# Kernel optimization log

Measured on AMD Instinct MI355X. Metric: run time of the kernel, lower is better.

## Reference

```python
"""Hybrid bidirectional encoder trunk with parallel head groups (Hymba-style).

Two consecutive layers are applied, with the same parameter arrays, to two request groups:
  x_prompt (BATCH, SEQ, D_MODEL), c_prompt (BATCH, D_MODEL)      -> y_prompt (BATCH, SEQ, D_MODEL)
  x_sample (DEC_BATCH, DEC_SEQ, D_MODEL), c_sample (DEC_BATCH, D_MODEL) -> y_sample (DEC_BATCH, DEC_SEQ, D_MODEL)
Each layer: adaLN-modulated RMSNorm -> one combined input projection whose columns are
partitioned among four parallel mixers (bidirectional chunked GLA, FNet Fourier mixing,
GQA with QK-RMSNorm and 2-D axial rotary, chunked gMLP spatial gating) plus a SiLU gate
path -> concat -> one output projection -> post RMSNorm -> gated residual add.
"""
import jax, jax.numpy as jnp
from jax import lax
import numpy as np

D_MODEL = 1024
BATCH = 4
SEQ = 4096
DEPTH = 2
DEC_BATCH = 2
DEC_SEQ = 8192

GRID_W = 64
A_HEADS = 4
A_DK = 32
A_DV = 64
A_W = A_HEADS * A_DV
A_KW = A_HEADS * A_DK
GLA_RANK = 16
GLA_GATE_NORM = 16.0
GLA_CHUNK = 64
B_GROUPS = 4
B_GC = 64
B_W = B_GROUPS * B_GC
C_HEADS = 8
C_KV = 2
C_HD = 64
C_W = C_HEADS * C_HD
C_KVW = C_KV * C_HD
Q_BLOCK = 128
ROPE_AXIS_DIM = C_HD // 2
ROPE_THETA = 10000.0
D_GROUPS = 4
D_GC = 64
D_W = D_GROUPS * D_GC
SGU_CHUNK = 128
D_MIX = A_W + B_W + C_W + D_W
IN_SPLITS = (A_KW, A_KW, A_W, 2 * GLA_RANK, B_W, C_W, C_KVW, C_KVW, D_W, D_W, D_MIX)
D_IN = 2 * A_KW + A_W + 2 * GLA_RANK + B_W + C_W + 2 * C_KVW + 2 * D_W + D_MIX
EPS = 1e-6


def rms_norm(x, g):
    xf = x.astype(jnp.float32)
    y = xf * lax.rsqrt(jnp.mean(xf * xf, axis=-1, keepdims=True) + EPS)
    return (y * g.astype(jnp.float32)).astype(x.dtype)


def gla_chunked(q, k, v, g, strict):
    """Chunked gated linear attention over positions (one direction).
    q, k, g: (B, N, H, dk); v: (B, N, H, dv); g = log forget gates (<= 0).
    o_t = sum_{s<=t (s<t if strict)} (q_t * prod_{r=s+1..t} a_r) . k_s  v_s
    """
    bsz, n, h, dk = q.shape
    dv = v.shape[-1]
    nc = n // GLA_CHUNK

    def chunks(t):
        return t.astype(jnp.float32).reshape(bsz, nc, GLA_CHUNK, h, t.shape[-1]).transpose(1, 0, 3, 2, 4)

    qc, kc, vc, gc = chunks(q), chunks(k), chunks(v), chunks(g)
    mask = jnp.tril(jnp.ones((GLA_CHUNK, GLA_CHUNK), dtype=bool), k=-1 if strict else 0)

    def step(state, inp):
        qi, ki, vi, gi = inp
        b = jnp.cumsum(gi, axis=-2)
        inter = jnp.einsum('bhtd,bhdv->bhtv', qi * jnp.exp(b), state)
        diff = b[:, :, :, None, :] - b[:, :, None, :, :]
        decay = jnp.exp(jnp.where(mask[:, :, None], diff, -jnp.inf))
        scores = jnp.einsum('bhtd,bhsd,bhtsd->bhts', qi, ki, decay)
        intra = jnp.einsum('bhts,bhsv->bhtv', scores, vi)
        b_last = b[:, :, -1:, :]
        state = jnp.exp(b_last[:, :, 0, :])[..., None] * state + jnp.einsum(
            'bhsd,bhsv->bhdv', ki * jnp.exp(b_last - b), vi)
        return state, inter + intra

    state0 = jnp.zeros((bsz, h, dk, dv), jnp.float32)
    _, out = lax.scan(step, state0, (qc, kc, vc, gc))
    return out.transpose(1, 0, 3, 2, 4).reshape(bsz, n, h, dv)


def gla_branch(q, k, v, lr, wg2_f, bg_f, wg2_b, bg_b, onorm_g):
    bsz, n, _ = q.shape
    q = q.reshape(bsz, n, A_HEADS, A_DK) * (A_DK ** -0.5)
    k = k.reshape(bsz, n, A_HEADS, A_DK)
    v = v.reshape(bsz, n, A_HEADS, A_DV)
    lr_f, lr_b = jnp.split(lr, 2, axis=-1)

    def log_gate(lr_d, w2, b2):
        logits = (lr_d @ w2 + b2).astype(jnp.float32)
        return (jax.nn.log_sigmoid(logits) / GLA_GATE_NORM).reshape(bsz, n, A_HEADS, A_DK)

    o_f = gla_chunked(q, k, v, log_gate(lr_f, wg2_f, bg_f), strict=False)
    flip = lambda t: jnp.flip(t, axis=1)
    o_b = flip(gla_chunked(flip(q), flip(k), flip(v), flip(log_gate(lr_b, wg2_b, bg_b)), strict=True))
    o = rms_norm(o_f + o_b, onorm_g)
    return o.reshape(bsz, n, A_W).astype(v.dtype)


def fnet_branch(u, fnet_w):
    bsz, n, _ = u.shape
    uf = u.astype(jnp.float32).reshape(bsz, n, B_GROUPS, B_GC)
    mixed = jnp.real(jnp.fft.fft2(uf, axes=(1, 3), norm="ortho"))
    return mixed.reshape(bsz, n, B_W).astype(u.dtype) @ fnet_w


def axial_rope_angles(n_tokens):
    rows = n_tokens // GRID_W
    row = jnp.repeat(jnp.arange(rows, dtype=jnp.float32), GRID_W)
    col = jnp.tile(jnp.arange(GRID_W, dtype=jnp.float32), rows)
    freqs = ROPE_THETA ** (-jnp.arange(0, ROPE_AXIS_DIM, 2, dtype=jnp.float32) / ROPE_AXIS_DIM)
    ang = jnp.concatenate([row[:, None] * freqs, col[:, None] * freqs], axis=-1)
    return jnp.cos(ang), jnp.sin(ang)


def apply_rope(x, cos, sin):
    xf = x.astype(jnp.float32).reshape(*x.shape[:-1], C_HD // 2, 2)
    x0, x1 = xf[..., 0], xf[..., 1]
    c = cos[None, :, None, :]
    s = sin[None, :, None, :]
    out = jnp.stack([x0 * c - x1 * s, x0 * s + x1 * c], axis=-1).reshape(x.shape)
    return out.astype(x.dtype)


def attention_branch(q, k, v, qn_g, kn_g):
    bsz, n, _ = q.shape
    nb = n // Q_BLOCK
    grp = C_HEADS // C_KV
    q = rms_norm(q.reshape(bsz, n, C_HEADS, C_HD), qn_g)
    k = rms_norm(k.reshape(bsz, n, C_KV, C_HD), kn_g)
    v = v.reshape(bsz, n, C_KV, C_HD)
    cos, sin = axial_rope_angles(n)
    q = apply_rope(q, cos, sin)
    k = apply_rope(k, cos, sin)
    qb = q.reshape(bsz, nb, Q_BLOCK, C_KV, grp, C_HD).transpose(1, 0, 3, 4, 2, 5)
    kt = k.transpose(0, 2, 1, 3)
    vt = v.transpose(0, 2, 1, 3)
    scale = C_HD ** -0.5

    def attend_block(qblk):
        s = jnp.einsum('bkgqd,bksd->bkgqs', qblk, kt).astype(jnp.float32) * scale
        p = jax.nn.softmax(s, axis=-1)
        return jnp.einsum('bkgqs,bksd->bkgqd', p.astype(vt.dtype), vt)

    o = lax.map(attend_block, qb)
    return o.transpose(1, 0, 4, 2, 3, 5).reshape(bsz, n, C_W)


def sgu_branch(u, v, norm_g, w_s, b_s):
    bsz, n, _ = u.shape
    nch = n // SGU_CHUNK
    vn = rms_norm(v, norm_g).reshape(bsz, nch, SGU_CHUNK, D_GROUPS, D_GC)
    mixed = jnp.einsum('gts,bnsgc->bntgc', w_s, vn) + b_s.T[None, None, :, :, None]
    return u * mixed.reshape(bsz, n, D_W)


def hybrid_layer(x, c, ada_w, ada_b, pre_g, post_g, w_in, gla_wg2_f, gla_bg_f, gla_wg2_b, gla_bg_b,
                 gla_onorm_g, fnet_w, q_norm_g, k_norm_g, sgu_norm_g, sgu_w, sgu_b, w_out):
    shift, scale, gate = jnp.split(jax.nn.silu(c) @ ada_w + ada_b, 3, axis=-1)
    h = rms_norm(x, pre_g) * (1 + scale[:, None, :]) + shift[:, None, :]
    proj = h @ w_in
    splits = [int(i) for i in np.cumsum(IN_SPLITS)[:-1]]
    a_q, a_k, a_v, a_lr, b_u, c_q, c_k, c_v, d_u, d_v, z = jnp.split(proj, splits, axis=-1)
    out_a = gla_branch(a_q, a_k, a_v, a_lr, gla_wg2_f, gla_bg_f, gla_wg2_b, gla_bg_b, gla_onorm_g)
    out_b = fnet_branch(b_u, fnet_w)
    out_c = attention_branch(c_q, c_k, c_v, q_norm_g, k_norm_g)
    out_d = sgu_branch(d_u, d_v, sgu_norm_g, sgu_w, sgu_b)
    mixed = jnp.concatenate([out_a, out_b, out_c, out_d], axis=-1) * jax.nn.silu(z)
    y = rms_norm(mixed @ w_out, post_g)
    return x + gate[:, None, :] * y


def setup_inputs(seed: int = 0) -> dict:
    key = jax.random.key(seed)
    ks = jax.random.split(key, 21)
    f32 = jnp.float32
    nrm = lambda k, shape, s: jax.random.normal(k, shape, f32) * s
    return {
        "x_prompt": nrm(ks[0], (BATCH, SEQ, D_MODEL), 1.0),
        "x_sample": nrm(ks[1], (DEC_BATCH, DEC_SEQ, D_MODEL), 1.0),
        "c_prompt": nrm(ks[2], (BATCH, D_MODEL), 1.0),
        "c_sample": nrm(ks[3], (DEC_BATCH, D_MODEL), 1.0),
        "ada_w": nrm(ks[4], (DEPTH, D_MODEL, 3 * D_MODEL), 0.5 * D_MODEL ** -0.5),
        "ada_b": nrm(ks[5], (DEPTH, 3 * D_MODEL), 0.02),
        "norm_pre_g": 1.0 + nrm(ks[6], (DEPTH, D_MODEL), 0.02),
        "norm_post_g": 1.0 + nrm(ks[7], (DEPTH, D_MODEL), 0.02),
        "w_in": nrm(ks[8], (DEPTH, D_MODEL, D_IN), D_MODEL ** -0.5),
        "gla_wg2_f": nrm(ks[9], (DEPTH, GLA_RANK, A_KW), GLA_RANK ** -0.5),
        "gla_bg_f": nrm(ks[10], (DEPTH, A_KW), 0.1),
        "gla_wg2_b": nrm(ks[11], (DEPTH, GLA_RANK, A_KW), GLA_RANK ** -0.5),
        "gla_bg_b": nrm(ks[12], (DEPTH, A_KW), 0.1),
        "gla_onorm_g": 1.0 + nrm(ks[13], (DEPTH, A_DV), 0.02),
        "fnet_w": nrm(ks[14], (DEPTH, B_W, B_W), B_W ** -0.5),
        "q_norm_g": 1.0 + nrm(ks[15], (DEPTH, C_HD), 0.02),
        "k_norm_g": 1.0 + nrm(ks[16], (DEPTH, C_HD), 0.02),
        "sgu_norm_g": 1.0 + nrm(ks[17], (DEPTH, D_W), 0.02),
        "sgu_w": nrm(ks[18], (DEPTH, D_GROUPS, SGU_CHUNK, SGU_CHUNK), SGU_CHUNK ** -0.5),
        "sgu_b": 1.0 + nrm(ks[19], (DEPTH, D_GROUPS, SGU_CHUNK), 0.02),
        "w_out": nrm(ks[20], (DEPTH, D_MIX, D_MODEL), D_MIX ** -0.5),
    }


def reference(x_prompt, x_sample, c_prompt, c_sample, ada_w, ada_b, norm_pre_g, norm_post_g, w_in,
              gla_wg2_f, gla_bg_f, gla_wg2_b, gla_bg_b, gla_onorm_g, fnet_w, q_norm_g, k_norm_g,
              sgu_norm_g, sgu_w, sgu_b, w_out):
    y_prompt = x_prompt
    y_sample = x_sample
    for l in range(DEPTH):
        layer_params = (ada_w[l], ada_b[l], norm_pre_g[l], norm_post_g[l], w_in[l],
                        gla_wg2_f[l], gla_bg_f[l], gla_wg2_b[l], gla_bg_b[l], gla_onorm_g[l],
                        fnet_w[l], q_norm_g[l], k_norm_g[l], sgu_norm_g[l], sgu_w[l], sgu_b[l], w_out[l])
        y_prompt = hybrid_layer(y_prompt, c_prompt, *layer_params)
        y_sample = hybrid_layer(y_sample, c_sample, *layer_params)
    return (y_prompt, y_sample)
```

## Files before the change

kernel.hip:

```cpp
#include <hip/hip_runtime.h>
#include <hip/hip_cooperative_groups.h>
#include <cstdio>
#include <cstdint>
namespace cg = cooperative_groups;
__device__ __forceinline__ int otid() { int t = threadIdx.x; asm volatile("" : "+v"(t)); return t; }
namespace pg8 {
#define PG8_LAS __attribute__((address_space(3)))
typedef unsigned short bf16_t;
typedef short bf16x8 __attribute__((ext_vector_type(8)));
typedef float f32x4 __attribute__((ext_vector_type(4)));
typedef unsigned u32x4 __attribute__((ext_vector_type(4)));
constexpr int BM = 256, BK = 64, HALF = 128, HTB = HALF * BK * 2  , STAGE_BYTES = 8 * HTB, NXCD = 8, WGM = 8;

__host__ __device__ __forceinline__ int lds_byte(int r, int c) { const int st = (r >> 4) * 2 + (c >> 5), rr = r & 15, cc = c & 31, ob = rr * 64 + cc * 2; return st * 1024 + (ob ^ (((ob >> 9) & 1) << 5)); }
__host__ __device__ __forceinline__ void stage_rc(int b, int& R, int& C) { const int st = b / 1024, sb = b % 1024, swz = sb ^ (((sb >> 9) & 1) << 5); R = (st >> 1) * 16 + swz / 64; C = (st & 1) * 32 + (swz % 64) / 2; }
__host__ __device__ __forceinline__ int perm32(int rho) { const int n = rho >> 4, i = rho & 15; return 8 * (i >> 2) + 4 * n + (i & 3); }

struct Unit { int pm, pn; };
struct Gemm { const bf16_t* A; const bf16_t* Bt; int M, N, K, lda, ldb; };

struct StaticOrder {
    int nM, nN, nwg, G, c;
    __host__ __device__ void init(int M, int N, int G_, int c_) { nM = M / BM; nN = N / BM; nwg = nM * nN; G = G_; c = c_; }
    __host__ __device__ bool next(int i, Unit& u) const {
// ... 348 lines not shown
    STEP(pB0,pB1,pA0,pA1,t,(t+3<NT),(t+1<NT),(t+1<NT));       ENDW(t);   RESC(); ROT();
    STEP(pA0,pA1,pB0,pB1,t+1,(t+4<NT),(t+2<NT),(t+2<NT));     ENDW(t+1); RESC(); ROT();
  }
  STEP(pB0,pB1,pA0,pA1,NT-1,false,false,false); RESC();
  { float sacc=pB0[0]+pB0[1]; _Pragma("unroll") for(int r=2;r<16;++r)sacc+=pB0[r]; _Pragma("unroll") for(int r=0;r<16;++r)sacc+=pB1[r]; l_reg+=sacc;
    pw0=(u32x4){PKW(pB0,0),PKW(pB0,2),PKW(pB0,4),PKW(pB0,6)};pw1=(u32x4){PKW(pB0,8),PKW(pB0,10),PKW(pB0,12),PKW(pB0,14)};pw2=(u32x4){PKW(pB1,0),PKW(pB1,2),PKW(pB1,4),PKW(pB1,6)};pw3=(u32x4){PKW(pB1,8),PKW(pB1,10),PKW(pB1,12),PKW(pB1,14)};
    SBAR(); pv(o,vb0+sl_cur,PAF(0),PAF(1),PAF(2),PAF(3)); }
  #undef PKW
  #undef PAF
  #undef VFR
  #undef PIN
  #undef MX3
  #undef GAPA
  #undef GAPB
  #undef EX
  #undef VRD
  #undef KRD
  #undef STEP
  #undef ENDW
  {auto rr=__builtin_amdgcn_permlane32_swap(__float_as_uint(l_reg),__float_as_uint(l_reg),false,false);l_reg=__uint_as_float(rr[0])+__uint_as_float(rr[1]);}
  if(hi==0)wsf[32+r32]=l_reg;asm volatile("s_waitcnt lgkmcnt(0)":::"memory");
  float rli[16];
  #pragma unroll
  for(int r=0;r<16;++r)rli[r]=__builtin_amdgcn_rcpf(wsf[32+crow(r,hi)]);
  bf16*Ow=Oblk+(long)wid*QBLK*DM;
  { bf16*stg=(bf16*)(shm+LDS_OST)+wid*2048;
    #pragma unroll
    for(int r=0;r<16;++r){const int orow=crow(r,hi);
      #pragma unroll
      for(int d0=0;d0<2;++d0)stg[orow*64+d0*32+r32]=__float2bfloat16(o[d0][r]*rli[r]);}
    asm volatile("s_waitcnt lgkmcnt(0)":::"memory");
    #pragma unroll
    for(int i=0;i<4;++i){const int row=i*8+(lane>>3),ch=lane&7; const u32x4 v=*(const u32x4*)(stg+row*64+ch*8); const u32x4 z=*(const u32x4*)(Ow+(long)row*DM+ch*8); u32x4 w;
      #pragma unroll
      for(int e=0;e<4;++e){ const float a0=__uint_as_float(v[e]<<16),a1=__uint_as_float(v[e]&0xffff0000u),z0=__uint_as_float(z[e]<<16),z1=__uint_as_float(z[e]&0xffff0000u);
        w[e]=cvtpk_s(a0*z0/(1.f+__expf(-z0)),a1*z1/(1.f+__expf(-z1))); }
      ATTN_STORE16(Ow+(long)row*DM+ch*8,w);} }
  asm volatile("s_waitcnt lgkmcnt(0)\n\ts_barrier":::"memory");
  #undef DMA_K
  #undef DMA_V
  #undef CMASK
  #undef START
  #undef RESC
  #undef ROT
}
constexpr int ATTN_LDS_BYTES=LDS_BYTES;
}
typedef unsigned short u16;
#define LAS __attribute__((address_space(3)))
#define DI __device__ __forceinline__
typedef unsigned v4u __attribute__((ext_vector_type(4)));
typedef unsigned v2u __attribute__((ext_vector_type(2)));
typedef float v4f __attribute__((ext_vector_type(4)));

constexpr int T_TOK = 32768, P1P = 2048, P2P = 1536;
constexpr int P1_Z = 0, P1_Q = 1280, P1_K = 1792, P1_V = 1920;
constexpr int P2_AQ = 0, P2_AK = 128, P2_AV = 256, P2_GF = 512, P2_GB = 640, P2_BU = 768, P2_DU = 1024, P2_DV = 1280, P2_U = 1024;
constexpr size_t MiB = 1u << 20;
constexpr size_t WS_DFT = 256 * 1024, WS_BAR = 512 * 1024, BAR_BYTES = 16384;
constexpr size_t WS_MOD = 0, WS_WIN = 2 * MiB, WS_WOUT = 16 * MiB, WS_WF = 21 * MiB, WS_U0 = 22 * MiB, WS_HB = 86 * MiB, WS_P2 = 150 * MiB, WS_DEC = 246 * MiB, WS_END = 247 * MiB;
constexpr size_t HB_GS = 0, HB_KC = 16 * MiB, HB_VC = 24 * MiB, HB_TP = 32 * MiB;
constexpr int LDS_BYTES = 147456;
constexpr float EPSN = 1e-6f;
constexpr float ATT_C2 = 0.125f * 1.4426950408889634f;

struct Params {
    const float *xp, *xs, *cp, *cs, *ada_w, *ada_b, *pre_g, *post_g, *w_in, *wg2f, *bgf, *wg2b, *bgb, *onorm_g, *fnet_w, *qn_g, *kn_g, *sgu_ng, *sgu_w, *sgu_b, *w_out;
    float* out; unsigned char* ws;
};
typedef const float* cfp;
struct Ctx { float* out; unsigned char* ws; LAS cfp* tab; };

DI float bf2f(u16 v) { return __uint_as_float((unsigned)v << 16); }
DI float bflo(unsigned w) { return __uint_as_float(w << 16); }
DI float bfhi(unsigned w) { return __uint_as_float(w & 0xffff0000u); }
DI unsigned f2bf(float f) { unsigned u = __float_as_uint(f); return (u + 0x7fffu + ((u >> 16) & 1u)) >> 16; }
DI unsigned pk2(float lo, float hi) { return f2bf(lo) | (f2bf(hi) << 16); }
DI float wave_sum(float v) {
#pragma unroll
    for (int o = 1; o < 64; o <<= 1) v += __shfl_xor(v, o);
    return v;
}
using pg8::silu_f;
DI float logsig(float x) { return fminf(x, 0.f) - log1pf(__expf(-fabsf(x))); }
DI void seq_info(int s, int& row0, int& N) { if (s < 4) { row0 = s * 4096; N = 4096; } else { row0 = 16384 + (s - 4) * 8192; N = 8192; } }
DI int row_seq(int r) { return r < 16384 ? (r >> 12) : 4 + ((r - 16384) >> 13); }
DI void unpack8(const v4u r, float (&f)[8]) { f[0] = bflo(r.x); f[1] = bfhi(r.x); f[2] = bflo(r.y); f[3] = bfhi(r.y); f[4] = bflo(r.z); f[5] = bfhi(r.z); f[6] = bflo(r.w); f[7] = bfhi(r.w); }
DI v4u pack8(const float (&f)[8]) { v4u r; r.x = pk2(f[0], f[1]); r.y = pk2(f[2], f[3]); r.z = pk2(f[4], f[5]); r.w = pk2(f[6], f[7]); return r; }
#define LDS_WAIT() asm volatile("s_waitcnt lgkmcnt(0)" ::: "memory")


typedef short bf16x8_t __attribute__((ext_vector_type(8)));
typedef float f32x4_t __attribute__((ext_vector_type(4)));
DI bf16x8_t ldfrag(const LAS u16* base, int pitch, int row0, int k0, int lane) { return *(const LAS bf16x8_t*)(base + (row0 + (lane & 15)) * pitch + k0 + 8 * (lane >> 4)); }
typedef short s16x4_t __attribute__((ext_vector_type(4)));
DI bf16x8_t ldfrag_tr(const LAS u16* base, int pitch, int k0, int n0, int lane) {
    const LAS u16* a0 = base + (k0 + 8 * (lane >> 4) + ((lane & 15) >> 2)) * pitch + n0 + 4 * (lane & 3);
    const s16x4_t lo = __builtin_amdgcn_ds_read_tr16_b64_v4i16((LAS s16x4_t*)a0), hi = __builtin_amdgcn_ds_read_tr16_b64_v4i16((LAS s16x4_t*)(a0 + 4 * pitch));
    return (bf16x8_t){lo[0], lo[1], lo[2], lo[3], hi[0], hi[1], hi[2], hi[3]};
}
#define MFMA16(a, b, c) __builtin_amdgcn_mfma_f32_16x16x32_bf16((a), (b), (c), 0, 0, 0)
DI float wave_prefix(float g, int lane) {
#pragma unroll
    for (int o = 1; o < 64; o <<= 1) { const float t = __shfl_up(g, o); if (lane >= o) g += t; }
    return g; }
DI float wave_suffix(float g, int lane) {
#pragma unroll
    for (int o = 1; o < 64; o <<= 1) { const float t = __shfl_down(g, o); if (lane + o < 64) g += t; }
    return g; }
DI int win_src_col(int j) {
    if (j < 1280) return 2080 + j;
    if (j < 1792) return 800 + (j - 1280);
    if (j < 1920) return 1312 + (j - 1792);
    if (j < 2048) return 1440 + (j - 1920);
    const int q = j - 2048;
    if (q < 512) return q;
    if (q < 768) return -1;
    if (q < 1024) return 544 + (q - 768);
    if (q < 1280) return 1568 + (q - 1024);
    return 1824 + (q - 1280);
}
DI void transpose_item(const float* W, int ldw, int src_n0, int K, u16* WT, int dst_n0, int k0, LAS float* scr, int lane) {
    float tv[32];
#pragma unroll
    for (int i = 0; i < 32; ++i) tv[i] = W[(size_t)(k0 + 2 * i + (lane >> 5)) * ldw + src_n0 + (lane & 31)];
#pragma unroll
    for (int i = 0; i < 32; ++i) scr[(2 * i + (lane >> 5)) * 33 + (lane & 31)] = tv[i];
    LDS_WAIT();
    const int c = lane & 7;
#pragma unroll
    for (int j = 0; j < 4; ++j) { const int n = (lane >> 3) + 8 * j; const LAS float* s = scr + (8 * c) * 33 + n;
        v4u o; o.x = pk2(s[0 * 33], s[1 * 33]); o.y = pk2(s[2 * 33], s[3 * 33]); o.z = pk2(s[4 * 33], s[5 * 33]); o.w = pk2(s[6 * 33], s[7 * 33]);
        *(v4u*)(WT + (size_t)(dst_n0 + n) * K + k0 + 8 * c) = o; }
    LDS_WAIT();
}
DI void phase0(const Ctx& p, LAS unsigned char* L) {
    const int tid = otid(), lane = tid & 63, wave = tid >> 6;
    const int gw = blockIdx.x * 8 + wave, NGW = gridDim.x * 8, gt = blockIdx.x * 512 + tid, NGT = gridDim.x * 512;
    LAS float* scr = (LAS float*)(L + wave * 16384);
    u16* WinT = (u16*)(p.ws + WS_WIN); u16* WoutT = (u16*)(p.ws + WS_WOUT); u16* WfT = (u16*)(p.ws + WS_WF); float* mod = (float*)(p.ws + WS_MOD);
    constexpr int I_IN = 16 * 112, I_OUT = 20 * 32, I_L = I_IN + I_OUT;
    for (int it = gw; it < 2 * I_L; it += NGW) {
        const int l = it / I_L; int r = it % I_L;
        if (r < I_IN) { const int kb = r / 112, nb = r % 112; const int src = win_src_col(nb * 32); if (src < 0) continue;
            transpose_item(p.tab[8] + (size_t)l * 1024 * 3360, 3360, src, 1024, WinT + (size_t)l * 3584 * 1024, nb * 32, kb * 64, scr, lane); }
        else { r -= I_IN; const int kb = r / 32, nb = r % 32;
            transpose_item(p.tab[20] + (size_t)l * 1280 * 1024, 1024, nb * 32, 1280, WoutT + (size_t)l * 1024 * 1280, nb * 32, kb * 64, scr, lane); }
    }
    for (int e = gt; e < 2 * 16 * 1024; e += NGT) { const int l = e >> 14, r = e & 16383, jg = r >> 10, k = r & 1023, dirb = jg >> 3, jj0 = (jg & 7) * 16;
        const float* wi = p.tab[8] + (size_t)l * 1024 * 3360 + (size_t)k * 3360 + 512 + dirb * 16; float wv[16];
#pragma unroll
        for (int r2 = 0; r2 < 16; ++r2) wv[r2] = wi[r2];
        const float* w2 = (dirb ? p.tab[11] : p.tab[9]) + l * 16 * 128 + jj0;
        for (int q = 0; q < 16; ++q) { float a = 0.f;
#pragma unroll
            for (int r2 = 0; r2 < 16; ++r2) a += wv[r2] * w2[r2 * 128 + q];
            WinT[(size_t)l * 3584 * 1024 + (size_t)(2560 + dirb * 128 + jj0 + q) * 1024 + k] = (u16)f2bf(a); } }
    { LAS float* trig = (LAS float*)(L + 126976);
        if (tid < 64) { trig[tid] = cospif((float)tid * (1.f / 32.f)); trig[64 + tid] = sinpif((float)tid * (1.f / 32.f)); }
        __syncthreads();
        for (int e = gt; e < 2 * 256 * 512; e += NGT) { const int l = e >> 17, r = e & 131071, n = r >> 9, kk = r & 511, im = kk >> 8, g = (kk & 255) >> 6, c = kk & 63;
            const float* fw = p.tab[14] + (size_t)l * 65536 + (size_t)(g * 64) * 256 + n; const LAS float* tb = trig + im * 64; float a = 0.f;
#pragma unroll 8
            for (int j2 = 0; j2 < 64; ++j2) a += tb[(j2 * c) & 63] * fw[j2 * 256];
            WfT[(size_t)l * 131072 + n * 512 + kk] = (u16)f2bf(a * 0.125f); } }
    { u16* dft = (u16*)(p.ws + WS_DFT);
        for (int e = gt; e < 4096; e += NGT) { const int k = e >> 6, n = e & 63; const float a = (float)((k * n) & 63) * (1.f / 32.f); dft[e] = (u16)f2bf(cospif(a)); dft[4096 + e] = (u16)f2bf(sinpif(a)); }
// ... 17 lines not shown
        for (int s = 0; s < 6; ++s) atomicAdd(mod + (size_t)(l * 6 + s) * 3072 + j, acc[s]);
    }
}

DI void add_branch(v4f (&v)[4], const u16* urow, const float* gate, const float* pg, int lane) {
    v4f u[4]; float ss = 0.f;
#pragma unroll
    for (int j = 0; j < 4; ++j) { const v2u r = *(const v2u*)(urow + 256 * j + 4 * lane); u[j] = (v4f){bflo(r.x), bfhi(r.x), bflo(r.y), bfhi(r.y)};
        ss += (u[j].x * u[j].x + u[j].y * u[j].y) + (u[j].z * u[j].z + u[j].w * u[j].w); }
    const float rstd = 1.f / sqrtf(wave_sum(ss) * (1.f / 1024.f) + EPSN);
#pragma unroll
    for (int j = 0; j < 4; ++j) { const v4f g = *(const v4f*)(gate + 256 * j + 4 * lane), q = *(const v4f*)(pg + 256 * j + 4 * lane); v[j] += g * (u[j] * rstd * q); }
}
DI void phaseA(const Ctx& p, int l) {
    const int tid = otid(), lane = tid & 63, wave = tid >> 6, gw = blockIdx.x * 8 + wave, NGW = gridDim.x * 8;
    const float* mod = (const float*)(p.ws + WS_MOD); const u16* U0 = (const u16*)(p.ws + WS_U0); u16* HB = (u16*)(p.ws + WS_HB);
    for (int row = gw; row < T_TOK; row += NGW) {
        const int s = row_seq(row);
        const float* xr = row < 16384 ? p.tab[0] + (size_t)row * 1024 : p.tab[1] + (size_t)(row - 16384) * 1024;
        v4f v[4];
#pragma unroll
        for (int j = 0; j < 4; ++j) v[j] = *(const v4f*)(xr + 256 * j + 4 * lane);
        if (l >= 1) add_branch(v, U0 + (size_t)row * 1024, mod + (size_t)(0 * 6 + s) * 3072 + 2048, p.tab[7], lane);
        if (l == 2) { add_branch(v, HB + (size_t)row * 1024, mod + (size_t)(1 * 6 + s) * 3072 + 2048, p.tab[7] + 1024, lane);
            float* o = p.out + (size_t)row * 1024;
#pragma unroll
            for (int j = 0; j < 4; ++j) *(v4f*)(o + 256 * j + 4 * lane) = v[j];
            continue; }
        float ss = 0.f;
#pragma unroll
        for (int j = 0; j < 4; ++j) ss += (v[j].x * v[j].x + v[j].y * v[j].y) + (v[j].z * v[j].z + v[j].w * v[j].w);
        const float rstd = 1.f / sqrtf(wave_sum(ss) * (1.f / 1024.f) + EPSN);
        const float* md = mod + (size_t)(l * 6 + s) * 3072;
#pragma unroll
        for (int j = 0; j < 4; ++j) { const int col = 256 * j + 4 * lane;
            const v4f sh = *(const v4f*)(md + col), scl = *(const v4f*)(md + 1024 + col), g = *(const v4f*)(p.tab[6] + l * 1024 + col);
            const v4f h = v[j] * rstd * g * (scl + 1.f) + sh;
            v2u o; o.x = pk2(h.x, h.y); o.y = pk2(h.z, h.w); *(v2u*)(HB + (size_t)row * 1024 + col) = o; }
    }
}

DI void qk_prep(const Ctx& p, int l) {
    const int tid = otid(), lane = tid & 63, wave = tid >> 6, gw = blockIdx.x * 8 + wave, NGW = gridDim.x * 8;
    u16* P1 = (u16*)p.out; const int i = lane & 31; unsigned* KC = (unsigned*)(p.ws + WS_HB + HB_KC); unsigned* VC = (unsigned*)(p.ws + WS_HB + HB_VC);
    const float freq = exp2f(-(float)(i & 15) * (13.287712379549449f / 16.f));
    const float gk0 = p.tab[16][l * 64 + 2 * i], gk1 = p.tab[16][l * 64 + 2 * i + 1];
    for (int rowb = gw * 4; rowb < T_TOK; rowb += NGW * 4) {
        unsigned wv[4][2];
#pragma unroll
        for (int r = 0; r < 4; ++r) { const unsigned* ptr = (const unsigned*)(P1 + (size_t)(rowb + r) * P1P + P1_Q);
#pragma unroll
            for (int it = 0; it < 2; ++it) wv[r][it] = ptr[(4 + it) * 64 + lane]; }
#pragma unroll
        for (int r = 0; r < 4; ++r) { const int row = rowb + r;
            const int s = row_seq(row); int row0, N; seq_info(s, row0, N); const int pos = row - row0;
            const float coord = (i < 16) ? (float)(pos >> 6) : (float)(pos & 63);
            float sn, cs; sincosf(coord * freq, &sn, &cs);
            unsigned* ptr = (unsigned*)(P1 + (size_t)row * P1P + P1_Q);
            const size_t cidx = ((size_t)row0 * 2 + (size_t)(lane >> 5) * N + pos) * 32 + i;
            { const unsigned w = wv[r][0]; const float x0 = bflo(w), x1 = bfhi(w);
                float ss = x0 * x0 + x1 * x1;
#pragma unroll
                for (int o = 1; o < 32; o <<= 1) ss += __shfl_xor(ss, o);
                const float rstd = 1.f / sqrtf(ss * (1.f / 64.f) + EPSN);
                const float y0 = x0 * rstd * gk0, y1 = x1 * rstd * gk1;
                KC[cidx] = pk2(y0 * cs - y1 * sn, y0 * sn + y1 * cs); }
            VC[cidx] = wv[r][1]; }
    }
}
DI void gla_scan_cols(LAS float* Gf, LAS float* Gb, int lane) {
    LAS float* G = (lane >> 5) ? Gb : Gf; const int d = lane & 31; float v[64];
#pragma unroll
    for (int i = 0; i < 64; ++i) v[i] = G[i * 33 + d];
    if (lane >> 5) {
#pragma unroll
        for (int i = 62; i >= 0; --i) v[i] += v[i + 1];
    } else {
#pragma unroll
        for (int i = 1; i < 64; ++i) v[i] += v[i - 1];
    }
#pragma unroll
    for (int i = 0; i < 64; ++i) G[i * 33 + d] = v[i];
}
struct GLoad { v4u g, k, v; };
DI GLoad gla_local_load(const Ctx& p, int item) {
    const int tid = otid(); const int gc = item >> 2, h = item & 3; const size_t rb = (size_t)gc * 64; const u16* P2 = (const u16*)(p.ws + WS_P2); GLoad r;
    { const int t2 = tid & 255, i = t2 >> 2, c = t2 & 3; const u16* q = P2 + (rb + i) * P2P + h * 32 + c * 8; const int dirb = tid >> 8;
        r.g = *(const v4u*)(q + (dirb ? P2_GB : P2_GF)); r.k = *(const v4u*)(q + P2_AK); }
    { const int i = tid >> 3, c = tid & 7; r.v = *(const v4u*)(P2 + (rb + i) * P2P + P2_AV + h * 64 + c * 8); }
    return r;
}
DI void gla_local_item(const Ctx& p, int l, int item, LAS float* F, const GLoad ld) {
    const int tid = otid(), lane = tid & 63, w = tid >> 6; const int gc = item >> 2, h = item & 3; const size_t rb = (size_t)gc * 64;
    const u16* P2 = (const u16*)(p.ws + WS_P2);
    LAS float* Gf = F; LAS float* Gb = Gf + 2112; LAS float* Kx = Gb + 2112; LAS u16* KDT = (LAS u16*)(Kx + 2112); LAS u16* VT = KDT + 2 * 64 * 40;
    { const int t2 = tid & 255, i = t2 >> 2, c = t2 & 3; const u16* r = P2 + (rb + i) * P2P + h * 32 + c * 8; float f[8];
        const int dirb = tid >> 8; const float* bias = p.tab[dirb ? 12 : 10] + l * 128 + h * 32 + c * 8; LAS float* G = dirb ? Gb : Gf;
        unpack8(ld.g, f);
#pragma unroll
        for (int q = 0; q < 8; ++q) G[i * 33 + c * 8 + q] = logsig(f[q] + bias[q]) * (1.f / 16.f);
        if (!dirb) { unpack8(ld.k, f);
#pragma unroll
            for (int q = 0; q < 8; ++q) Kx[i * 33 + c * 8 + q] = f[q]; } }
    { const int i = tid >> 3, c = tid & 7; *(LAS v4u*)(VT + i * 72 + c * 8) = ld.v; }
    __syncthreads();
    if (w == 0) gla_scan_cols(Gf, Gb, lane);
    __syncthreads();
    u16* GS = (u16*)(p.ws + WS_HB + HB_GS); float* DEC = (float*)(p.ws + WS_DEC); const size_t slot = (size_t)(gc * 4 + h) * 2;
#pragma unroll
    for (int r = 0; r < 8; ++r) { const int e = tid + r * 512, d = e & 31, i = (e >> 5) & 63, dir = e >> 11; const LAS float* G = dir ? Gb : Gf;
        const float bl = G[(dir ? 0 : 63) * 33 + d];
        KDT[(dir * 64 + i) * 40 + d] = (u16)f2bf(Kx[i * 33 + d] * __expf(bl - G[i * 33 + d])); }
    if (tid < 64) { const int dir = tid >> 5, d = tid & 31; DEC[(slot + dir) * 32 + d] = __expf((dir ? Gb : Gf)[(dir ? 0 : 63) * 33 + d]); }
    __syncthreads();
    { const int dir = w >> 2, mt = (w >> 1) & 1;
#pragma unroll
        for (int q = 0; q < 2; ++q) { const int nt = (w & 1) * 2 + q; f32x4_t acc = {0.f, 0.f, 0.f, 0.f};
#pragma unroll
            for (int ks = 0; ks < 2; ++ks) acc = MFMA16(ldfrag_tr(KDT + dir * 64 * 40, 40, ks * 32, mt * 16, lane), ldfrag_tr(VT, 72, ks * 32, nt * 16, lane), acc);
#pragma unroll
            for (int j = 0; j < 4; ++j) GS[(slot + dir) * 2048 + (mt * 16 + 4 * (lane >> 4) + j) * 64 + nt * 16 + (lane & 15)] = (u16)f2bf(acc[j]); } }
    __syncthreads();
}
DI void sgu_item(const Ctx& p, int l, int item, LAS float* F) {
    const int tid = otid(), lane = tid & 63, w = tid >> 6; const int ch = item >> 2, g = item & 3; const size_t rb = (size_t)ch * 128;
    const u16* P2 = (const u16*)(p.ws + WS_P2); u16* P1 = (u16*)p.out;
    LAS float* OUTF = F; LAS u16* WB = (LAS u16*)(F + 128 * 65); LAS u16* VNT = WB + 128 * 136;
    v4u pu[2], pz[2];
#pragma unroll
    for (int r = 0; r < 2; ++r) { const int task = tid + r * 512, t = task >> 3, c8 = (task & 7) * 8; pu[r] = *(const v4u*)(P2 + (rb + t) * P2P + P2_DU + g * 64 + c8); pz[r] = *(const v4u*)(P1 + (rb + t) * P1P + 1024 + g * 64 + c8); }
    { const int row = tid >> 2, qt = tid & 3; const u16* dv = P2 + (rb + row) * P2P + P2_DV; float ss = 0.f; float f[8];
#pragma unroll
        for (int c = 0; c < 8; ++c) { unpack8(*(const v4u*)(dv + qt * 64 + c * 8), f);
#pragma unroll
            for (int q = 0; q < 8; ++q) ss += f[q] * f[q]; }
        ss += __shfl_xor(ss, 1); ss += __shfl_xor(ss, 2);
        const float rstd = 1.f / sqrtf(ss * (1.f / 256.f) + EPSN); const float* ng = p.tab[17] + l * 256 + g * 64 + qt * 16;
#pragma unroll
        for (int c = 0; c < 2; ++c) { unpack8(*(const v4u*)(dv + g * 64 + qt * 16 + c * 8), f);
#pragma unroll
            for (int q = 0; q < 8; ++q) f[q] = f[q] * rstd * ng[c * 8 + q];
            *(LAS v4u*)(VNT + row * 72 + qt * 16 + c * 8) = pack8(f); } }
    { const float* wsrc = p.tab[18] + (size_t)(l * 4 + g) * 16384;
#pragma unroll
        for (int r = 0; r < 8; ++r) { const int idx = tid + r * 512, t = idx >> 5, s4 = (idx & 31) * 4; const v4f v = *(const v4f*)(wsrc + idx * 4);
            v2u o; o.x = pk2(v.x, v.y); o.y = pk2(v.z, v.w); *(LAS v2u*)(WB + t * 136 + s4) = o; } }
    __syncthreads();
    {
#pragma unroll
        for (int nt = 0; nt < 4; ++nt) { f32x4_t acc = {0.f, 0.f, 0.f, 0.f};
#pragma unroll
            for (int ks = 0; ks < 4; ++ks) acc = MFMA16(ldfrag(WB, 136, w * 16, ks * 32, lane), ldfrag_tr(VNT, 72, ks * 32, nt * 16, lane), acc);
#pragma unroll
            for (int j = 0; j < 4; ++j) OUTF[(w * 16 + 4 * (lane >> 4) + j) * 65 + nt * 16 + (lane & 15)] = acc[j]; } }
    __syncthreads();
#pragma unroll
    for (int r = 0; r < 2; ++r) { const int task = tid + r * 512, t = task >> 3, c8 = (task & 7) * 8; float acc[8];
#pragma unroll
        for (int e = 0; e < 8; ++e) acc[e] = OUTF[t * 65 + c8 + e];
        const float bias = p.tab[19][(l * 4 + g) * 128 + t];
        float uu[8], zz[8]; unpack8(pu[r], uu);
        u16* mz = P1 + (rb + t) * P1P + 1024 + g * 64 + c8; unpack8(pz[r], zz);
#pragma unroll
        for (int e = 0; e < 8; ++e) acc[e] = (acc[e] + bias) * uu[e] * silu_f(zz[e]);
        *(v4u*)mz = pack8(acc); }
    __syncthreads();
}
template <int N1> DI void fnet1_body(const Ctx& p, int row0, int N, int n2, int cb, LAS float* F) {
    constexpr int PN = N1 + 8, MT = N1 / 16, NTW = MT;
    const int tid = otid(), lane = tid & 63, w = tid >> 6;
    const u16* P2 = (const u16*)(p.ws + WS_P2); u16* TP = (u16*)(p.ws + WS_HB + HB_TP);
    const u16* Cg = (const u16*)(p.ws + WS_DFT) + (N1 == 64 ? 0 : 8192); const u16* Sg = Cg + N1 * N1;
    LAS float* tw = F; LAS u16* XT = (LAS u16*)(F + 256); LAS u16* FC = XT + N1 * 136; LAS u16* FS = FC + N1 * PN; LAS u16* OUT = FC;
#pragma unroll
    for (int r = 0; r < N1 / 32; ++r) { const int idx = tid + r * 512, n1 = idx >> 4, c = idx & 15; const v4u raw = *(const v4u*)(P2 + (size_t)(row0 + n1 * 64 + n2) * P2P + P2_BU + cb * 128 + c * 8);
        *(LAS v4u*)(XT + n1 * 136 + c * 8) = raw; }
#pragma unroll
    for (int r = 0; r < N1 * N1 / 8 / 512; ++r) { const int idx = tid + r * 512, k1 = idx / (N1 / 8), c = idx % (N1 / 8);
        *(LAS v4u*)(FC + k1 * PN + c * 8) = *(const v4u*)(Cg + k1 * N1 + c * 8); *(LAS v4u*)(FS + k1 * PN + c * 8) = *(const v4u*)(Sg + k1 * N1 + c * 8); }
    if (tid < N1) { const float ph = 2.f * (float)((n2 * tid) & (N - 1)) / (float)N; tw[2 * tid] = cospif(ph); tw[2 * tid + 1] = sinpif(ph); }
    __syncthreads();
    f32x4_t ac[NTW], as[NTW];
#pragma unroll
    for (int q = 0; q < NTW; ++q) { const int id = w + 8 * q, mt = id % MT, nt = id / MT; ac[q] = (f32x4_t){0.f, 0.f, 0.f, 0.f}; as[q] = ac[q];
#pragma unroll
        for (int ks = 0; ks < N1 / 32; ++ks) { const bf16x8_t b = ldfrag_tr(XT, 136, ks * 32, nt * 16, lane);
            ac[q] = MFMA16(ldfrag(FC, PN, mt * 16, ks * 32, lane), b, ac[q]); as[q] = MFMA16(ldfrag(FS, PN, mt * 16, ks * 32, lane), b, as[q]); } }
    __syncthreads();
    const float scale = 1.f / sqrtf((float)N1);
#pragma unroll
    for (int q = 0; q < NTW; ++q) { const int id = w + 8 * q, mt = id % MT, nt = id / MT;
#pragma unroll
        for (int j = 0; j < 4; ++j) { const int k1 = mt * 16 + 4 * (lane >> 4) + j, col = nt * 16 + (lane & 15); const float cw = tw[2 * k1], sw = tw[2 * k1 + 1];
            const float tr = ac[q][j], ti = -as[q][j];
            OUT[k1 * 256 + col] = (u16)f2bf((tr * cw + ti * sw) * scale); OUT[k1 * 256 + 128 + col] = (u16)f2bf((ti * cw - tr * sw) * scale); } }
    __syncthreads();
#pragma unroll
    for (int r = 0; r < N1 / 16; ++r) { const int idx = tid + r * 512, k1 = idx >> 5, c = idx & 31;
        const v4u v = *(const LAS v4u*)(OUT + k1 * 256 + c * 8);
        *(v4u*)(TP + (size_t)(row0 + k1 * 64 + n2) * 512 + (c >> 4) * 256 + cb * 128 + (c & 15) * 8) = v; }
    __syncthreads();
}
DI void fnet1_item(const Ctx& p, int item, LAS float* F) {
    const int s = item >> 7, r = item & 127, n2 = r >> 1, cb = r & 1; int row0, N; seq_info(s, row0, N);
    if (N == 4096) fnet1_body<64>(p, row0, N, n2, cb, F); else fnet1_body<128>(p, row0, N, n2, cb, F);
}
struct F2Load { v4u t[8]; };
DI F2Load fnet2_load(const Ctx& p, int item) {
    const int tid = otid(); int s, k1; if (item < 256) { s = item >> 6; k1 = item & 63; } else { s = 4 + ((item - 256) >> 7); k1 = (item - 256) & 127; }
    int row0, N; seq_info(s, row0, N); const u16* TP = (const u16*)(p.ws + WS_HB + HB_TP); F2Load r;
#pragma unroll
    for (int q = 0; q < 8; ++q) { const int idx = tid + q * 512, n2 = idx >> 6, c = idx & 63; r.t[q] = *(const v4u*)(TP + (size_t)(row0 + k1 * 64 + n2) * 512 + c * 8); }
    return r;
}
DI void fnet2_item(const Ctx& p, int item, LAS float* F, const F2Load ld) {
    const int tid = otid(), lane = tid & 63, w = tid >> 6; int s, k1; if (item < 256) { s = item >> 6; k1 = item & 63; } else { s = 4 + ((item - 256) >> 7); k1 = (item - 256) & 127; }
    int row0, N; seq_info(s, row0, N); const int N1 = N >> 6;
    u16* P2 = (u16*)(p.ws + WS_P2); const u16* TP = (const u16*)(p.ws + WS_HB + HB_TP); const u16* Cg = (const u16*)(p.ws + WS_DFT); const u16* Sg = Cg + 4096;
    LAS u16* BT = (LAS u16*)F; LAS u16* A1 = BT + 128 * 264; LAS u16* A2 = A1 + 64 * 136; LAS u16* OUT = BT;
#pragma unroll
    for (int r = 0; r < 8; ++r) { const int idx = tid + r * 512, n2 = idx >> 6, c = idx & 63; *(LAS v4u*)(BT + ((c >> 5) * 64 + n2) * 264 + (c & 31) * 8) = ld.t[r]; }
    { const int k2 = tid >> 3, c8 = (tid & 7) * 8; const v4u c = *(const v4u*)(Cg + k2 * 64 + c8), sv = *(const v4u*)(Sg + k2 * 64 + c8); const v4u ns = sv ^ (v4u){0x80008000u, 0x80008000u, 0x80008000u, 0x80008000u};
        *(LAS v4u*)(A1 + k2 * 136 + c8) = c; *(LAS v4u*)(A1 + k2 * 136 + 64 + c8) = sv; *(LAS v4u*)(A2 + k2 * 136 + c8) = ns; *(LAS v4u*)(A2 + k2 * 136 + 64 + c8) = c; }
    __syncthreads();
    f32x4_t acc[16]; const LAS u16* Aw = (w < 4) ? A1 : A2; const int mt = w & 3;
#pragma unroll
// ... 115 lines not shown
    unsigned sum, cnt, mine, sp = 0u;
    for (;;) {
        sum = 0u; cnt = 0u; mine = 0u;
#pragma unroll
        for (unsigned j = 0; j < 16; ++j) { const unsigned c = xb_ld(&bar[XB_XCNT(j)]); sum += c; cnt += (c > 0u) ? 1u : 0u; mine = (j == x) ? c : mine; }
        if (sum == G) break;
        __builtin_amdgcn_s_sleep(1);
        if ((++sp & 255u) == 0u) { if (xb_ld(&bar[XB_TMO])) break; if (sp > XB_SPIN_CAP) { atomicAdd(&bar[XB_TMO], 1u); break; } }
    }
    nloc = mine > 0u ? mine : 1u; nx = cnt > 0u ? cnt : 1u;
}

__device__ __forceinline__ void xcd_barrier(const XcdBarrier& b) {
    asm volatile("s_waitcnt vmcnt(0)" ::: "memory");
    __syncthreads();
    if (threadIdx.x == 0) {
        unsigned* bar = b.bar;
        __builtin_amdgcn_s_waitcnt(0);
        unsigned nloc = b.st[0], nx = b.st[1];
        if (nloc == 0u) { xcd_barrier_complete(bar, b.x, nloc, nx); b.st[0] = nloc; b.st[1] = nx; }
        const unsigned old = xb_add(&bar[XB_XSUB(b.x)], 1u);
        const unsigned gen = old / nloc;
        if (old + 1u == (gen + 1u) * nloc) {
            __builtin_amdgcn_fence(__ATOMIC_RELEASE, "agent");
            asm volatile("s_waitcnt vmcnt(0)" ::: "memory");
            const unsigned og = xb_add(&bar[XB_TOP], 1u);
            const unsigned tg = og / nx;
            if (og + 1u == (tg + 1u) * nx) xb_add(&bar[XB_TOPGEN], 1u);
            else XB_SPIN(xb_ld(&bar[XB_TOPGEN]) == tg, bar);
            __builtin_amdgcn_fence(__ATOMIC_ACQUIRE, "agent");
            xb_add(&bar[XB_XGEN(b.x)], 1u);
            asm volatile("s_waitcnt vmcnt(0)" ::: "memory");
        } else {
            XB_SPIN(xb_ld(&bar[XB_XGEN(b.x)]) == gen, bar);
            __builtin_amdgcn_fence(__ATOMIC_ACQUIRE, "agent");
            asm volatile("s_waitcnt vmcnt(0)" ::: "memory");
        }
    }
    __syncthreads();
}


#ifndef GM
#define GM 7
#endif
#ifndef PH
#define PH 1023
#endif
__global__ void __launch_bounds__(512, 2) fwd_kernel(Params kp) {
    extern __shared__ __attribute__((aligned(16))) unsigned char lds[];
    cg::grid_group grid = cg::this_grid();
    LAS unsigned char* L = (LAS unsigned char*)lds; LAS float* F = (LAS float*)lds;
    const int G = gridDim.x, bid = blockIdx.x;
    Ctx p; p.out = kp.out; p.ws = kp.ws; p.tab = (LAS cfp*)(L + 131072);
    if (otid() == 0) { p.tab[0] = kp.xp; p.tab[1] = kp.xs; p.tab[2] = kp.cp; p.tab[3] = kp.cs; p.tab[4] = kp.ada_w; p.tab[5] = kp.ada_b; p.tab[6] = kp.pre_g; p.tab[7] = kp.post_g; p.tab[8] = kp.w_in;
        p.tab[9] = kp.wg2f; p.tab[10] = kp.bgf; p.tab[11] = kp.wg2b; p.tab[12] = kp.bgb; p.tab[13] = kp.onorm_g; p.tab[14] = kp.fnet_w; p.tab[15] = kp.qn_g; p.tab[16] = kp.kn_g; p.tab[17] = kp.sgu_ng;
        p.tab[18] = kp.sgu_w; p.tab[19] = kp.sgu_b; p.tab[20] = kp.w_out; }
    volatile LAS unsigned* bst = (volatile LAS unsigned*)(L + 131072 + 256);
    if (otid() < 4) bst[otid()] = 0u;
    __syncthreads();
    const XcdBarrier xbar = xcd_barrier_post((unsigned*)(p.ws + WS_BAR), bst);
    u16* P1 = (u16*)p.out; u16* P2 = (u16*)(p.ws + WS_P2); u16* HB = (u16*)(p.ws + WS_HB); u16* U0 = (u16*)(p.ws + WS_U0);


#if PH & 1
    phase0(p, L);
#endif
    grid.sync();
    for (int step = 0; step < 12; ++step) {
        const int l = step / 6, ph = step % 6;
        bool do_gemm = false; pg8::Gemm g{nullptr, nullptr, T_TOK, 0, 0, 0, 0}; pg8::EpiX E{0, nullptr, 0, nullptr, 0, 0};
        if (ph == 0) {
#if PH & 2
            phaseA(p, l);
#endif
        } else if (ph == 1) {
            g.A = HB; g.Bt = (const u16*)(p.ws + WS_WIN) + (size_t)l * 3584 * 1024; g.N = 3584; g.K = 1024; g.lda = 1024; g.ldb = 1024;
            E.mode = 0; E.O1 = P1; E.ld1 = P1P; E.O2 = P2; E.ld2 = P2P; do_gemm = true;
        } else if (ph == 2) {
#if PH & 4
            qk_prep(p, l);
#endif
#if PH & 8
            { GLoad nx = gla_local_load(p, bid < 2048 ? bid : 0); for (int it = bid; it < 2048; it += G) { const GLoad cur = nx; if (it + G < 2048) nx = gla_local_load(p, it + G); gla_local_item(p, l, it, F, cur); } }
#endif
#if PH & 16
            for (int it = bid; it < 1024; it += G) sgu_item(p, l, it, F);
#endif
#if PH & 32
            for (int it = bid; it < 768; it += G) fnet1_item(p, it, F);
#endif
        } else if (ph == 3) {
#if PH & 64
            for (int it = bid; it < 192; it += G) gla_scan_item(p, it);
#endif
#if PH & 128
            { F2Load nx = fnet2_load(p, bid < 512 ? bid : 0); for (int it = bid; it < 512; it += G) { const F2Load cur = nx; if (it + G < 512) nx = fnet2_load(p, it + G); fnet2_item(p, it, F, cur); } }
#endif
            __syncthreads();
#ifndef SKIP_ATTN
            for (int u = ((G & 7) == 0 ? (bid & 7) * (G >> 3) + (bid >> 3) : bid); u < 1024; u += G) {
                int s, h, qb;
                if (u < 512) { s = u >> 7; const int r = u & 127; h = r >> 4; qb = r & 15; } else { const int u2 = u - 512; s = 4 + (u2 >> 8); const int r = u2 & 255; h = r >> 5; qb = r & 31; }
                int row0, N; seq_info(s, row0, N);
                const attn_body::bf16* Pb = (const attn_body::bf16*)P1;
                const attn_body::bf16* KCb = (const attn_body::bf16*)(p.ws + WS_HB + HB_KC) + ((size_t)row0 * 2 + (size_t)(h >> 2) * N) * 64;
                const attn_body::bf16* VCb = (const attn_body::bf16*)(p.ws + WS_HB + HB_VC) + ((size_t)row0 * 2 + (size_t)(h >> 2) * N) * 64;
                attn_body::attn_unit<8>(Pb + (size_t)(row0 + qb * 256) * P1P + P1_Q + h * 64, KCb, VCb,
                                        (attn_body::bf16*)P1 + (size_t)(row0 + qb * 256) * P1P + 512 + h * 64, N >> 6, (char*)lds, qb * 256, p.tab[15] + l * 64);
            }
#endif
        } else if (ph == 4) {
#if PH & 256
            if (G == 256) { const int i0 = bid < 128 ? bid * 7 : 896 + (bid - 128) * 9, i1 = i0 + (bid < 128 ? 7 : 9);
                OLoad nx = gla_out_load(p, i0); for (int it = i0; it < i1; ++it) { const OLoad cur = nx; if (it + 1 < i1) nx = gla_out_load(p, it + 1); gla_out_item(p, l, it, F, cur); } }
            else { OLoad nx = gla_out_load(p, bid < 2048 ? bid : 0); for (int it = bid; it < 2048; it += G) { const OLoad cur = nx; if (it + G < 2048) nx = gla_out_load(p, it + G); gla_out_item(p, l, it, F, cur); } }
#endif
            g.A = P2 + P2_U; g.Bt = (const u16*)(p.ws + WS_WF) + (size_t)l * 131072; g.N = 256; g.K = 512; g.lda = P2P; g.ldb = 512;
            E.mode = 2; E.O1 = P1; E.ld1 = P1P; E.col_off = 256; do_gemm = true;
        } else {
            g.A = P1; g.Bt = (const u16*)(p.ws + WS_WOUT) + (size_t)l * 1024 * 1280; g.N = 1024; g.K = 1280; g.lda = P1P; g.ldb = 1280;
            E.mode = 1; E.O1 = (l == 0) ? U0 : HB; E.ld1 = 1024; do_gemm = true;
        }
#if GM
        if (do_gemm) { pg8::StaticOrder S; S.init(T_TOK, g.N, G, bid); pg8::gemm_phase<pg8::EpiX, pg8::StaticOrder, PG8_ALIGN, PG8_SP2>(L, g, S, E); }
#endif
        xcd_barrier(xbar);
    }
#if PH & 2
    phaseA(p, 2);
#endif
}

extern "C" void kernel_launch(void* const* d_in, const int* in_sizes, int n_in, void* d_out, int out_size, void* d_ws, size_t ws_size, hipStream_t stream) {
    static int grid = 0;
    if (grid == 0) {
        if (n_in != 21 || out_size != T_TOK * 1024 || ws_size < WS_END) { fprintf(stderr, "kernel_launch: unexpected sizes n_in %d out %d ws %zu\n", n_in, out_size, ws_size); grid = -1; return; }
        int dev = 0, cus = 0, per_cu = 0;
        (void)hipGetDevice(&dev); (void)hipDeviceGetAttribute(&cus, hipDeviceAttributeMultiprocessorCount, dev);
        if (hipFuncSetAttribute((const void*)fwd_kernel, hipFuncAttributeMaxDynamicSharedMemorySize, LDS_BYTES) != hipSuccess) { fprintf(stderr, "kernel_launch: hipFuncSetAttribute failed\n"); grid = -1; return; }
        if (hipOccupancyMaxActiveBlocksPerMultiprocessor(&per_cu, (const void*)fwd_kernel, 512, LDS_BYTES) != hipSuccess || per_cu < 1) { fprintf(stderr, "kernel_launch: occupancy query gave %d\n", per_cu); per_cu = 1; }
        (void)hipGetLastError();
        grid = cus * 1;
        fprintf(stderr, "kernel_launch: grid %d (per_cu %d) ws %zu\n", grid, per_cu, ws_size);
    }
    if (grid < 0) return;
    Params p{};
    const float** pp = (const float**)&p;
    for (int i = 0; i < 21; ++i) pp[i] = (const float*)d_in[i];
    p.out = (float*)d_out; p.ws = (unsigned char*)d_ws;
    if (hipMemsetAsync((char*)d_ws + WS_MOD, 0, 2 * 6 * 3072 * sizeof(float), stream) != hipSuccess) { fprintf(stderr, "kernel_launch: memset failed\n"); return; }
    if (hipMemsetAsync((char*)d_ws + WS_BAR, 0, BAR_BYTES, stream) != hipSuccess) { fprintf(stderr, "kernel_launch: memset failed\n"); return; }
    void* args[] = {&p};
    hipError_t e = hipLaunchCooperativeKernel((const void*)fwd_kernel, dim3(grid), dim3(512), args, LDS_BYTES, stream);
    if (e != hipSuccess) fprintf(stderr, "cooperative launch failed: %s (grid %d)\n", hipGetErrorString(e), grid);
}
```

Baseline: 2.251 ms.

## Process two GLA heads per work item, reuse staged SGU weights, use fast log

GLA local items now cover two heads per chunk, so there are half as many items, each holding two heads' gates, keys and values in LDS. The scan runs on two waves and the barriers are shared across both heads. SGU items skip re-staging the spatial weight matrix when the grid stride keeps the same group index on a block, which saves repeated fp32-to-bf16 weight conversion. logsig switches from log1pf to __logf(1+x), trading a little accuracy for cheaper math. The costs are higher LDS footprint and register pressure per block, and the weight reuse depends on the block visiting the same group on every iteration.

```diff
diff --git a/kernel.hip b/kernel.hip
--- a/kernel.hip
+++ b/kernel.hip
@@ -454,7 +454,7 @@
     return v;
 }
 using pg8::silu_f;
-DI float logsig(float x) { return fminf(x, 0.f) - log1pf(__expf(-fabsf(x))); }
+DI float logsig(float x) { return fminf(x, 0.f) - __logf(1.f + __expf(-fabsf(x))); }
 DI void seq_info(int s, int& row0, int& N) { if (s < 4) { row0 = s * 4096; N = 4096; } else { row0 = 16384 + (s - 4) * 8192; N = 8192; } }
 DI int row_seq(int r) { return r < 16384 ? (r >> 12) : 4 + ((r - 16384) >> 13); }
 DI void unpack8(const v4u r, float (&f)[8]) { f[0] = bflo(r.x); f[1] = bfhi(r.x); f[2] = bflo(r.y); f[3] = bfhi(r.y); f[4] = bflo(r.z); f[5] = bfhi(r.z); f[6] = bflo(r.w); f[7] = bfhi(r.w); }
@@ -638,38 +638,45 @@
 #pragma unroll
     for (int i = 0; i < 64; ++i) G[i * 33 + d] = v[i];
 }
-struct GLoad { v4u g, k, v; };
+struct GLoad { v4u g[2], k[2], v[2]; };
 DI GLoad gla_local_load(const Ctx& p, int item) {
-    const int tid = otid(); const int gc = item >> 2, h = item & 3; const size_t rb = (size_t)gc * 64; const u16* P2 = (const u16*)(p.ws + WS_P2); GLoad r;
-    { const int t2 = tid & 255, i = t2 >> 2, c = t2 & 3; const u16* q = P2 + (rb + i) * P2P + h * 32 + c * 8; const int dirb = tid >> 8;
-        r.g = *(const v4u*)(q + (dirb ? P2_GB : P2_GF)); r.k = *(const v4u*)(q + P2_AK); }
-    { const int i = tid >> 3, c = tid & 7; r.v = *(const v4u*)(P2 + (rb + i) * P2P + P2_AV + h * 64 + c * 8); }
+    const int tid = otid(); const int gc = item >> 1, hp = item & 1; const size_t rb = (size_t)gc * 64; const u16* P2 = (const u16*)(p.ws + WS_P2); GLoad r;
+#pragma unroll
+    for (int hh = 0; hh < 2; ++hh) { const int h = 2 * hp + hh;
+        { const int t2 = tid & 255, i = t2 >> 2, c = t2 & 3; const u16* q = P2 + (rb + i) * P2P + h * 32 + c * 8; const int dirb = tid >> 8;
+            r.g[hh] = *(const v4u*)(q + (dirb ? P2_GB : P2_GF)); r.k[hh] = *(const v4u*)(q + P2_AK); }
+        { const int i = tid >> 3, c = tid & 7; r.v[hh] = *(const v4u*)(P2 + (rb + i) * P2P + P2_AV + h * 64 + c * 8); } }
     return r;
 }
 DI void gla_local_item(const Ctx& p, int l, int item, LAS float* F, const GLoad ld) {
-    const int tid = otid(), lane = tid & 63, w = tid >> 6; const int gc = item >> 2, h = item & 3; const size_t rb = (size_t)gc * 64;
-    const u16* P2 = (const u16*)(p.ws + WS_P2);
-    LAS float* Gf = F; LAS float* Gb = Gf + 2112; LAS float* Kx = Gb + 2112; LAS u16* KDT = (LAS u16*)(Kx + 2112); LAS u16* VT = KDT + 2 * 64 * 40;
-    { const int t2 = tid & 255, i = t2 >> 2, c = t2 & 3; const u16* r = P2 + (rb + i) * P2P + h * 32 + c * 8; float f[8];
-        const int dirb = tid >> 8; const float* bias = p.tab[dirb ? 12 : 10] + l * 128 + h * 32 + c * 8; LAS float* G = dirb ? Gb : Gf;
-        unpack8(ld.g, f);
-#pragma unroll
-        for (int q = 0; q < 8; ++q) G[i * 33 + c * 8 + q] = logsig(f[q] + bias[q]) * (1.f / 16.f);
-        if (!dirb) { unpack8(ld.k, f);
-#pragma unroll
-            for (int q = 0; q < 8; ++q) Kx[i * 33 + c * 8 + q] = f[q]; } }
-    { const int i = tid >> 3, c = tid & 7; *(LAS v4u*)(VT + i * 72 + c * 8) = ld.v; }
-    __syncthreads();
-    if (w == 0) gla_scan_cols(Gf, Gb, lane);
-    __syncthreads();
-    u16* GS = (u16*)(p.ws + WS_HB + HB_GS); float* DEC = (float*)(p.ws + WS_DEC); const size_t slot = (size_t)(gc * 4 + h) * 2;
-#pragma unroll
-    for (int r = 0; r < 8; ++r) { const int e = tid + r * 512, d = e & 31, i = (e >> 5) & 63, dir = e >> 11; const LAS float* G = dir ? Gb : Gf;
-        const float bl = G[(dir ? 0 : 63) * 33 + d];
-        KDT[(dir * 64 + i) * 40 + d] = (u16)f2bf(Kx[i * 33 + d] * __expf(bl - G[i * 33 + d])); }
-    if (tid < 64) { const int dir = tid >> 5, d = tid & 31; DEC[(slot + dir) * 32 + d] = __expf((dir ? Gb : Gf)[(dir ? 0 : 63) * 33 + d]); }
-    __syncthreads();
-    { const int dir = w >> 2, mt = (w >> 1) & 1;
+    const int tid = otid(), lane = tid & 63, w = tid >> 6; const int gc = item >> 1, hp = item & 1;
+    constexpr int HF = 3 * 2112 + (2 * 64 * 40 + 64 * 72) / 2;
+#pragma unroll
+    for (int hh = 0; hh < 2; ++hh) { const int h = 2 * hp + hh; LAS float* Gf = F + hh * HF; LAS float* Gb = Gf + 2112; LAS float* Kx = Gb + 2112; LAS u16* KDT = (LAS u16*)(Kx + 2112); LAS u16* VT = KDT + 2 * 64 * 40;
+        { const int t2 = tid & 255, i = t2 >> 2, c = t2 & 3; float f[8];
+            const int dirb = tid >> 8; const float* bias = p.tab[dirb ? 12 : 10] + l * 128 + h * 32 + c * 8; LAS float* G = dirb ? Gb : Gf;
+            unpack8(ld.g[hh], f);
+#pragma unroll
+            for (int q = 0; q < 8; ++q) G[i * 33 + c * 8 + q] = logsig(f[q] + bias[q]) * (1.f / 16.f);
+            if (!dirb) { unpack8(ld.k[hh], f);
+#pragma unroll
+                for (int q = 0; q < 8; ++q) Kx[i * 33 + c * 8 + q] = f[q]; } }
+        { const int i = tid >> 3, c = tid & 7; *(LAS v4u*)(VT + i * 72 + c * 8) = ld.v[hh]; } }
+    __syncthreads();
+    if (w < 2) { LAS float* Gf = F + w * HF; gla_scan_cols(Gf, Gf + 2112, lane); }
+    __syncthreads();
+    u16* GS = (u16*)(p.ws + WS_HB + HB_GS); float* DEC = (float*)(p.ws + WS_DEC);
+#pragma unroll
+    for (int hh = 0; hh < 2; ++hh) { const int h = 2 * hp + hh; LAS float* Gf = F + hh * HF; LAS float* Gb = Gf + 2112; LAS float* Kx = Gb + 2112; LAS u16* KDT = (LAS u16*)(Kx + 2112); const size_t slot = (size_t)(gc * 4 + h) * 2;
+#pragma unroll
+        for (int r = 0; r < 8; ++r) { const int e = tid + r * 512, d = e & 31, i = (e >> 5) & 63, dir = e >> 11; const LAS float* G = dir ? Gb : Gf;
+            const float bl = G[(dir ? 0 : 63) * 33 + d];
+            KDT[(dir * 64 + i) * 40 + d] = (u16)f2bf(Kx[i * 33 + d] * __expf(bl - G[i * 33 + d])); }
+        if (tid < 64) { const int dir = tid >> 5, d = tid & 31; DEC[(slot + dir) * 32 + d] = __expf((dir ? Gb : Gf)[(dir ? 0 : 63) * 33 + d]); } }
+    __syncthreads();
+#pragma unroll
+    for (int hh = 0; hh < 2; ++hh) { const int h = 2 * hp + hh; LAS u16* KDT = (LAS u16*)(F + hh * HF + 3 * 2112); LAS u16* VT = KDT + 2 * 64 * 40; const size_t slot = (size_t)(gc * 4 + h) * 2;
+        const int dir = w >> 2, mt = (w >> 1) & 1;
 #pragma unroll
         for (int q = 0; q < 2; ++q) { const int nt = (w & 1) * 2 + q; f32x4_t acc = {0.f, 0.f, 0.f, 0.f};
 #pragma unroll
@@ -678,7 +685,7 @@
             for (int j = 0; j < 4; ++j) GS[(slot + dir) * 2048 + (mt * 16 + 4 * (lane >> 4) + j) * 64 + nt * 16 + (lane & 15)] = (u16)f2bf(acc[j]); } }
     __syncthreads();
 }
-DI void sgu_item(const Ctx& p, int l, int item, LAS float* F) {
+DI void sgu_item(const Ctx& p, int l, int item, LAS float* F, bool stage_w) {
     const int tid = otid(), lane = tid & 63, w = tid >> 6; const int ch = item >> 2, g = item & 3; const size_t rb = (size_t)ch * 128;
     const u16* P2 = (const u16*)(p.ws + WS_P2); u16* P1 = (u16*)p.out;
     LAS float* OUTF = F; LAS u16* WB = (LAS u16*)(F + 128 * 65); LAS u16* VNT = WB + 128 * 136;
@@ -697,7 +704,7 @@
 #pragma unroll
             for (int q = 0; q < 8; ++q) f[q] = f[q] * rstd * ng[c * 8 + q];
             *(LAS v4u*)(VNT + row * 72 + qt * 16 + c * 8) = pack8(f); } }
-    { const float* wsrc = p.tab[18] + (size_t)(l * 4 + g) * 16384;
+    if (stage_w) { const float* wsrc = p.tab[18] + (size_t)(l * 4 + g) * 16384;
 #pragma unroll
         for (int r = 0; r < 8; ++r) { const int idx = tid + r * 512, t = idx >> 5, s4 = (idx & 31) * 4; const v4f v = *(const v4f*)(wsrc + idx * 4);
             v2u o; o.x = pk2(v.x, v.y); o.y = pk2(v.z, v.w); *(LAS v2u*)(WB + t * 136 + s4) = o; } }
@@ -979,10 +986,10 @@
             qk_prep(p, l);
 #endif
 #if PH & 8
-            { GLoad nx = gla_local_load(p, bid < 2048 ? bid : 0); for (int it = bid; it < 2048; it += G) { const GLoad cur = nx; if (it + G < 2048) nx = gla_local_load(p, it + G); gla_local_item(p, l, it, F, cur); } }
+            { GLoad nx = gla_local_load(p, bid < 1024 ? bid : 0); for (int it = bid; it < 1024; it += G) { const GLoad cur = nx; if (it + G < 1024) nx = gla_local_load(p, it + G); gla_local_item(p, l, it, F, cur); } }
 #endif
 #if PH & 16
-            for (int it = bid; it < 1024; it += G) sgu_item(p, l, it, F);
+            for (int it = bid; it < 1024; it += G) sgu_item(p, l, it, F, (it == bid) || (G & 3) != 0);
 #endif
 #if PH & 32
             for (int it = bid; it < 768; it += G) fnet1_item(p, it, F);
```

Result: faster. 2.149 ms (-4.5%).
